# Performance work log

Hardware: AMD Instinct MI355X
Metric: run time of the kernel (lower is better)

## Reference

```python
import jax, jax.numpy as jnp
from jax import lax
import numpy as np

D_MODEL = 1024
BATCH = 2
SEQ = 8192
DEPTH = 1
DEC_BATCH = 8
DEC_SEQ = 32
PAST_LEN = 4096

CHUNK = 64
Q_BLOCK = 128
H_A = 8
NOPE = 64
ROPE = 32
DV = 64
Q_RANK = 384
KV_RANK = 256
ROPE_BASE = 10000.0
H_B = 8
D_HB = 64
D_FF = 2816
CONV_W = 3
EPS = 1e-6
NEG = -1e30
MLA_SCALE = (NOPE + ROPE) ** -0.5
SB_SCALE = D_HB ** -0.5
IN_SPLITS = [int(v) for v in np.cumsum([Q_RANK, KV_RANK, ROPE, H_B * D_HB, H_B * D_HB, H_B * D_HB, D_MODEL])]
N_IN = Q_RANK + KV_RANK + ROPE + 3 * H_B * D_HB + 2 * D_MODEL


def rms_norm(x, g):
    xf = x.astype(jnp.float32)
    y = xf * lax.rsqrt(jnp.mean(xf * xf, axis=-1, keepdims=True) + EPS)
    return (y * g.astype(jnp.float32)).astype(x.dtype)


def rope_tables(pos, dtype):
    inv = ROPE_BASE ** (-jnp.arange(0, ROPE, 2, dtype=jnp.float32) / ROPE)
    ang = pos.astype(jnp.float32)[:, None] * inv[None, :]
    return jnp.cos(ang).astype(dtype), jnp.sin(ang).astype(dtype)


def apply_rope(x, cos, sin):
    x1, x2 = x[..., :ROPE // 2], x[..., ROPE // 2:]
    return jnp.concatenate([x1 * cos - x2 * sin, x2 * cos + x1 * sin], axis=-1)


def mixer_inputs(h, pos, w_in, g_q_lat, w_uq, g_kv_lat):
    B, T, _ = h.shape
    p = h @ w_in
    q_lat, c_kv, k_r, q_b, k_b, v_b, g_a, g_b = jnp.split(p, IN_SPLITS, axis=-1)
    q = (rms_norm(q_lat, g_q_lat) @ w_uq).reshape(B, T, H_A, NOPE + ROPE)
    cos, sin = rope_tables(pos, h.dtype)
    q_nope = q[..., :NOPE]
    q_rope = apply_rope(q[..., NOPE:], cos[:, None, :], sin[:, None, :])
    k_rope = apply_rope(k_r, cos, sin)
    c_kv = rms_norm(c_kv, g_kv_lat)
    shp = (B, T, H_B, D_HB)
    return (q_nope, q_rope, c_kv, k_rope, q_b.reshape(shp), k_b.reshape(shp), v_b.reshape(shp),
            jax.nn.sigmoid(g_a), jax.nn.sigmoid(g_b))


def expand_latent(c_kv, w_uk, w_uv):
    B, S, _ = c_kv.shape
    return (c_kv @ w_uk).reshape(B, S, H_A, NOPE), (c_kv @ w_uv).reshape(B, S, H_A, DV)


def mla_attend(q_nope, q_rope, qpos, k_nope, k_rope, v, kpos):
    s = (jnp.einsum('bqhd,bshd->bhqs', q_nope, k_nope)
         + jnp.einsum('bqhr,bsr->bhqs', q_rope, k_rope)).astype(jnp.float32) * MLA_SCALE
    mask = (kpos[None, :] // CHUNK) <= (qpos[:, None] // CHUNK)
    p = jax.nn.softmax(jnp.where(mask, s, NEG), axis=-1)
    return jnp.einsum('bhqs,bshd->bqhd', p.astype(v.dtype), v)


def sb_attend(q, qpos, k, v, kpos):
    z = jnp.einsum('bqhd,bshd->bhqs', q, k).astype(jnp.float32) * SB_SCALE
    mask = kpos[None, :] < qpos[:, None]
    sp = jnp.where(mask, jax.nn.softplus(z), 0.0)
    later = lax.cumsum(sp, axis=3, reverse=True) - sp
    a = jnp.where(mask, jnp.exp(jax.nn.log_sigmoid(z) - later), 0.0)
    return jnp.einsum('bhqs,bshd->bqhd', a.astype(v.dtype), v)


def sweep_query_blocks(attend, qs, qpos, kvs, kpos):
    B, T = qs[0].shape[:2]
    nb = T // Q_BLOCK
    qs_b = tuple(jnp.moveaxis(q.reshape((B, nb, Q_BLOCK) + q.shape[2:]), 1, 0) for q in qs)
    qpos_b = qpos.reshape(nb, Q_BLOCK)

    def body(args):
        return attend(*args[:-1], args[-1], *kvs, kpos)

    out = lax.map(body, qs_b + (qpos_b,))
    return jnp.moveaxis(out, 0, 1).reshape((B, T) + out.shape[3:])


def conv_ffn(h, conv_state, w_up, conv_w, conv_b, w_down):
    T = h.shape[1]
    u = h @ w_up
    u_ext = jnp.concatenate([conv_state, u], axis=1)
    y = conv_b
    for i in range(CONV_W):
        y = y + conv_w[i] * u_ext[:, i:i + T]
    a, b = jnp.split(y, 2, axis=-1)
    return (jax.nn.gelu(a, approximate=True) * b) @ w_down, u_ext[:, T:]


def encoder_layer(x, c, pos, past, w_ada, b_ada, g_pre_mix, g_post_mix, g_pre_ffn, g_post_ffn,
                  w_in, g_q_lat, w_uq, g_kv_lat, w_uk, w_uv, w_proj_a, w_proj_b, w_out,
                  w_up, conv_w, conv_b, w_down):
    B, T, _ = x.shape
    ada = jax.nn.silu(c) @ w_ada + b_ada
    sh1, sc1, gt1, sh2, sc2, gt2 = [a[:, None, :] for a in jnp.split(ada, 6, axis=-1)]
    h = rms_norm(x, g_pre_mix) * (1 + sc1) + sh1
    q_nope, q_rope, c_kv, k_rope, q_b, k_b, v_b, g_a, g_b = mixer_inputs(h, pos, w_in, g_q_lat, w_uq, g_kv_lat)
    if past is None:
        k_nope, v_a = expand_latent(c_kv, w_uk, w_uv)
        o_a = sweep_query_blocks(mla_attend, (q_nope, q_rope), pos, (k_nope, k_rope, v_a), pos)
        o_b = sweep_query_blocks(sb_attend, (q_b,), pos, (k_b, v_b), pos)
        conv_state = jnp.zeros((B, CONV_W - 1, 2 * D_FF), x.dtype)
    else:
        past_ckv, past_krope, past_k, past_v, conv_state = past
        kpos = jnp.arange(past_ckv.shape[1] + T, dtype=jnp.int32)
        k_nope, v_a = expand_latent(jnp.concatenate([past_ckv, c_kv], axis=1), w_uk, w_uv)
        o_a = mla_attend(q_nope, q_rope, pos, k_nope, jnp.concatenate([past_krope, k_rope], axis=1), v_a, kpos)
        o_b = sb_attend(q_b, pos, jnp.concatenate([past_k, k_b], axis=1),
                        jnp.concatenate([past_v, v_b], axis=1), kpos)
    merged = (g_a * (o_a.reshape(B, T, H_A * DV) @ w_proj_a)
              + g_b * (o_b.reshape(B, T, H_B * D_HB) @ w_proj_b))
    x = x + gt1 * rms_norm(merged @ w_out, g_post_mix)
    h2 = rms_norm(x, g_pre_ffn) * (1 + sc2) + sh2
    f, new_conv = conv_ffn(h2, conv_state, w_up, conv_w, conv_b, w_down)
    x = x + gt2 * rms_norm(f, g_post_ffn)
    return x, (c_kv, k_rope, k_b, v_b, new_conv)


def setup_inputs(seed: int = 0) -> dict:
    key = jax.random.key(seed)
    ks = iter(jax.random.split(key, 40))
    nrm = lambda shape, s=1.0: jax.random.normal(next(ks), shape, jnp.float32) * s
    gain = lambda n: 1.0 + nrm((DEPTH, n), 0.05)
    L = DEPTH
    return {
        "x_prompt": nrm((BATCH, SEQ, D_MODEL)),
        "x_sample": nrm((DEC_BATCH, DEC_SEQ, D_MODEL)),
        "cache_mla_ckv": nrm((L, DEC_BATCH, PAST_LEN, KV_RANK)),
        "cache_mla_krope": nrm((L, DEC_BATCH, PAST_LEN, ROPE)),
        "cache_sb_k": nrm((L, DEC_BATCH, PAST_LEN, H_B, D_HB)),
        "cache_sb_v": nrm((L, DEC_BATCH, PAST_LEN, H_B, D_HB)),
        "state_ffn_conv": nrm((L, DEC_BATCH, CONV_W - 1, 2 * D_FF)),
        "c_prompt": nrm((BATCH, D_MODEL)),
        "c_sample": nrm((DEC_BATCH, D_MODEL)),
        "w_ada": nrm((L, D_MODEL, 6 * D_MODEL), D_MODEL ** -0.5),
        "b_ada": nrm((L, 6 * D_MODEL), 0.01),
        "g_pre_mix": gain(D_MODEL),
        "g_post_mix": gain(D_MODEL),
        "g_pre_ffn": gain(D_MODEL),
        "g_post_ffn": gain(D_MODEL),
        "w_in": nrm((L, D_MODEL, N_IN), D_MODEL ** -0.5),
        "g_q_lat": gain(Q_RANK),
        "w_uq": nrm((L, Q_RANK, H_A * (NOPE + ROPE)), Q_RANK ** -0.5),
        "g_kv_lat": gain(KV_RANK),
        "w_uk": nrm((L, KV_RANK, H_A * NOPE), KV_RANK ** -0.5),
        "w_uv": nrm((L, KV_RANK, H_A * DV), KV_RANK ** -0.5),
        "w_proj_a": nrm((L, H_A * DV, D_MODEL), (H_A * DV) ** -0.5),
        "w_proj_b": nrm((L, H_B * D_HB, D_MODEL), (H_B * D_HB) ** -0.5),
        "w_out": nrm((L, D_MODEL, D_MODEL), D_MODEL ** -0.5),
        "w_up": nrm((L, D_MODEL, 2 * D_FF), D_MODEL ** -0.5),
        "conv_w": nrm((L, CONV_W, 2 * D_FF), CONV_W ** -0.5),
        "conv_b": nrm((L, 2 * D_FF), 0.01),
        "w_down": nrm((L, D_FF, D_MODEL), D_FF ** -0.5),
    }


def reference(x_prompt, x_sample, cache_mla_ckv, cache_mla_krope, cache_sb_k, cache_sb_v, state_ffn_conv,
              c_prompt, c_sample, w_ada, b_ada, g_pre_mix, g_post_mix, g_pre_ffn, g_post_ffn,
              w_in, g_q_lat, w_uq, g_kv_lat, w_uk, w_uv, w_proj_a, w_proj_b, w_out,
              w_up, conv_w, conv_b, w_down):
    past_len = cache_mla_ckv.shape[2]
    pos_p = jnp.arange(x_prompt.shape[1], dtype=jnp.int32)
    pos_s = past_len + jnp.arange(x_sample.shape[1], dtype=jnp.int32)
    xp, xs = x_prompt, x_sample
    st_p = [[] for _ in range(5)]
    st_s = [[] for _ in range(5)]
    for l in range(DEPTH):
        w = (w_ada[l], b_ada[l], g_pre_mix[l], g_post_mix[l], g_pre_ffn[l], g_post_ffn[l],
             w_in[l], g_q_lat[l], w_uq[l], g_kv_lat[l], w_uk[l], w_uv[l], w_proj_a[l], w_proj_b[l], w_out[l],
             w_up[l], conv_w[l], conv_b[l], w_down[l])
        xp, sp = encoder_layer(xp, c_prompt, pos_p, None, *w)
        past = (cache_mla_ckv[l], cache_mla_krope[l], cache_sb_k[l], cache_sb_v[l], state_ffn_conv[l])
        xs, ss = encoder_layer(xs, c_sample, pos_s, past, *w)
        for i in range(5):
            st_p[i].append(sp[i])
            st_s[i].append(ss[i])
    p_ckv, p_kr, p_k, p_v, p_conv = [jnp.stack(a, axis=0) for a in st_p]
    s_ckv, s_kr, s_k, s_v, s_conv = [jnp.stack(a, axis=0) for a in st_s]
    return (xp, xs, p_ckv, p_kr, p_k, p_v, p_conv, s_ckv, s_kr, s_k, s_v, s_conv)
```

## Files before the change

kernel.hip:

```cpp
#include <hip/hip_runtime.h>
#include <hip/hip_cooperative_groups.h>
#include <stdint.h>
#include <stdio.h>
#include <string.h>
namespace cg = cooperative_groups;

typedef unsigned short bf16_t;
typedef short bf16x8 __attribute__((ext_vector_type(8)));
typedef short s16x4 __attribute__((ext_vector_type(4)));
typedef float f32x2 __attribute__((ext_vector_type(2)));
typedef float f32x4 __attribute__((ext_vector_type(4)));
typedef float f32x16 __attribute__((ext_vector_type(16)));
typedef unsigned u32x2 __attribute__((ext_vector_type(2)));
typedef unsigned u32x4 __attribute__((ext_vector_type(4)));
typedef __bf16 bf2_t __attribute__((ext_vector_type(2)));
#define DI __device__ __forceinline__

constexpr int DM = 1024, TP = 8192, MP = 16384, MS = 256, MT = 16640, PAST = 4096, SKEYS = 4128, SKP = 4160;
constexpr int KVROWS = MP + 8 * SKEYS;
constexpr int KVROWS_PAD = KVROWS + 64;
constexpr int DFF = 2816, DFF2 = 5632;
constexpr float EPS = 1e-6f;
constexpr float LOG2E = 1.4426950408889634f, LN2 = 0.6931471805599453f;
constexpr int NTHREADS = 512;
constexpr int LDS_BYTES = 131072 + 8192;
constexpr long O_Y = 0, O_CKV_P = 17039360, O_KR_P = 21233664, O_SBK_P = 21757952, O_SBV_P = 30146560, O_CONV_P = 38535168,
               O_CKV_S = 38557696, O_KR_S = 38623232, O_SBK_S = 38631424, O_SBV_S = 38762496, O_CONV_S = 38893568;

struct TJob { const float* src; const float* kscale; bf16_t* dst; int lds, coff, ldd, Klen, Nlen, zero, tile0, pad; };
constexpr int NTJ = 22;

struct Params {
    const float *x_p, *x_s, *c_ckv, *c_kr, *c_sbk, *c_sbv, *c_conv, *c_p, *c_s;
    const float *w_ada, *b_ada, *g_pre_mix, *g_post_mix, *g_pre_ffn, *g_post_ffn, *g_kv, *conv_w, *conv_b;
    float* out;
    bf16_t *WupT, *WdownT, *WinT, *WgT, *WuqT, *WukvT, *WpaT, *WpbT, *WoutT;
    float* ropeT; float* ada; unsigned* ctr; unsigned* bar;
    bf16_t *h, *o, *qlat, *latent, *krope, *kb, *vbT_p, *vbT_s, *qb, *q, *kva, *vaT_p, *vaT_s, *gates, *merged, *m2, *h2, *u, *g, *f;
    TJob tj[NTJ]; int ntj_tiles; int phase_lo, phase_hi, pad0;
};

#define LAS __attribute__((address_space(3)))
typedef const Params __attribute__((address_space(4))) * KP;
DI KP kparams() { KP p = (KP)__builtin_amdgcn_kernarg_segment_ptr(); asm volatile("" : "+s"(p)); return p; }
DI int otid() { int t = threadIdx.x; asm volatile("" : "+v"(t)); return t; }
DI int obid() { int b = blockIdx.x; asm volatile("" : "+s"(b)); return b; }
DI int ogrid() { int g = gridDim.x; asm volatile("" : "+s"(g)); return g; }
DI unsigned pk2(float a, float b) { f32x2 f = {a, b}; bf2_t r = __builtin_convertvector(f, bf2_t); return __builtin_bit_cast(unsigned, r); }
DI float bf_lo(unsigned u) { return __uint_as_float(u << 16); }
DI float bf_hi(unsigned u) { return __uint_as_float(u & 0xffff0000u); }
DI int kvrow_of(int row) { if (row < MP) return row; const int r = row - MP; return MP + (r >> 5) * SKEYS + PAST + (r & 31); }
DI int pos_of(int row) { return row < MP ? (row & (TP - 1)) : PAST + ((row - MP) & 31); }
DI int ada_b(int row) { return row < MP ? (row >> 13) : 2 + ((row - MP) >> 5); }
DI float sigmoidf_(float x) { return 1.0f / (1.0f + __expf(-x)); }

constexpr int BM = 256, BK = 64, HALF = 128, HT = HALF * BK;
DI int lds_byte(int r, int c) { int st = (r >> 4) * 2 + (c >> 5), rr = r & 15, cc = c & 31, ob = rr * 64 + cc * 2; return st * 1024 + (ob ^ (((ob >> 9) & 1) << 5)); }
DI void stage_rc(int b, int& R, int& C) { int st = b / 1024, sb = b % 1024, swz = sb ^ (((sb >> 9) & 1) << 5); R = (st >> 1) * 16 + swz / 64; C = (st & 1) * 32 + (swz % 64) / 2; }

enum { E_INPROJ = 0, E_GATE, E_UQ, E_UKV, E_PROJA, E_PROJB, E_PLAIN, E_UP };
struct GemmDesc { const bf16_t* A; const bf16_t* Bt; bf16_t* C; int lda, ldb, ldc, K, nM, nN, epi, start; };

constexpr int HTB = HT * 2;
#define SA(b, h) (((b) * 2 + (h)) * HTB)
#define SB(b, h) ((4 + (b) * 2 + (h)) * HTB)
#define STAGE(bufoff, gbase, voff) do { _Pragma("unroll") for (int _i = 0; _i < 2; ++_i) \
    __builtin_amdgcn_global_load_lds((const unsigned*)((const char*)(gbase) + (voff)[_i]), (LAS unsigned*)(ldsl + (bufoff) + ldsw + _i * 8192), 16, 0, 0); } while (0)
#define LDA(dst, b, h) do { _Pragma("unroll") for (int m = 0; m < 4; ++m) _Pragma("unroll") for (int k = 0; k < 2; ++k) dst[m][k] = *(const LAS bf16x8*)(ldsl + SA(b, h) + aoff + m * 2048 + k * 1024); } while (0)
#define LDB(dst, b, h) do { _Pragma("unroll") for (int n = 0; n < 2; ++n) _Pragma("unroll") for (int k = 0; k < 2; ++k) dst[n][k] = *(const LAS bf16x8*)(ldsl + SB(b, h) + boff + n * 2048 + k * 1024); } while (0)
#define MMA(ai, bj, At, Bt_) do { __builtin_amdgcn_s_setprio(1); _Pragma("unroll") for (int m = 0; m < 4; ++m) _Pragma("unroll") for (int n = 0; n < 2; ++n) _Pragma("unroll") for (int k = 0; k < 2; ++k) \
      acc[ai][bj][m][n] = __builtin_amdgcn_mfma_f32_16x16x32_bf16(Bt_[n][k], At[m][k], acc[ai][bj][m][n], 0, 0, 0); \
    __builtin_amdgcn_s_setprio(0); } while (0)
#define WAIT_V(n) asm volatile("s_waitcnt vmcnt(" #n ")" ::: "memory")
#define WAIT_L(n) asm volatile("s_waitcnt lgkmcnt(" #n ")" ::: "memory")
#define BAR __builtin_amdgcn_s_barrier()
#define SCHED __builtin_amdgcn_sched_barrier(0)
#define ZERO_ACC do { _Pragma("unroll") for (int a_ = 0; a_ < 2; ++a_) _Pragma("unroll") for (int b_ = 0; b_ < 2; ++b_) _Pragma("unroll") for (int m_ = 0; m_ < 4; ++m_) _Pragma("unroll") for (int n_ = 0; n_ < 2; ++n_) \
    acc[a_][b_][m_][n_] = (f32x4){0.f, 0.f, 0.f, 0.f}; } while (0)

#define EPI_ROWS for (int ai = 0; ai < 2; ++ai) for (int m = 0; m < 4; ++m, ({ asm volatile("" ::: "memory"); }))
#define EPI_COLS for (int bj = 0; bj < 2; ++bj) for (int n = 0; n < 2; ++n)

DI float dpp_xor1(float x) { return __int_as_float(__builtin_amdgcn_mov_dpp(__float_as_int(x), 0xB1, 0xF, 0xF, true)); }
DI float dpp_xor2(float x) { return __int_as_float(__builtin_amdgcn_mov_dpp(__float_as_int(x), 0x4E, 0xF, 0xF, true)); }
DI f32x4 quad_transpose(f32x4 v, int i) {
    { const float a = (i & 1) ? v[0] : v[1], c = (i & 1) ? v[2] : v[3]; const float ra = dpp_xor1(a), rc = dpp_xor1(c);
      if (i & 1) { v[0] = ra; v[2] = rc; } else { v[1] = ra; v[3] = rc; } }
    { const float a = (i & 2) ? v[0] : v[2], c = (i & 2) ? v[1] : v[3]; const float ra = dpp_xor2(a), rc = dpp_xor2(c);
      if (i & 2) { v[0] = ra; v[1] = rc; } else { v[2] = ra; v[3] = rc; } }
    return v;
}
DI void store_bf4(bf16_t* p, f32x4 v) { u32x2 w; w.x = pk2(v[0], v[1]); w.y = pk2(v[2], v[3]); *(u32x2*)p = w; }

DI int unit_at(int k, int bid, int G, int nM, int nN, int start) {
    if (G != 256) { const int u = (bid + G - (start % G)) % G + k * G; return u < nM * nN ? u : -1; }
    const int x = bid & 7, l = ((bid >> 3) + start) & 31, cnt = nM >> 3, mainn = cnt * nN, j = l + 32 * k;
    if (j < mainn) { const int pn = j / cnt, rm = j - pn * cnt; return (x + 8 * rm) * nN + pn; }
    const int idx = x + 8 * (j - mainn);
    if (idx < (nM & 7) * nN) return (8 * cnt + idx / nN) * nN + idx % nN;
    return -1;
}

DI void gemm_run(const GemmDesc& d, char* lds) {
    LAS char* ldsl = (LAS char*)lds;
    float* xl = (float*)(lds + 131072);
    float* xp = (float*)(lds + 131072 + 4096);
    const int G = ogrid(), bid_ = obid(), first = unit_at(0, bid_, G, d.nM, d.nN, d.start);
// ... 158 lines not shown
#pragma unroll
                    EPI_COLS { const int c = cbase - 512 + bj * 128 + n * 16; const f32x4 vtr = quad_transpose(acc[ai][bj][m][n], qi);
                        if (row4 < KVROWS) store_bf4(vt + (long)(c + qi) * ldv, vtr); }
                } }
        } break;
        case E_PROJA: case E_PROJB: {
            const int goff = d.epi == E_PROJA ? 0 : 1024;
#pragma unroll
            EPI_ROWS { const int row = rbase + ai * 128 + m * 16;
#pragma unroll
                EPI_COLS { const int c = cbase + bj * 128 + n * 16; const u32x2 gw = *(const u32x2*)(P->gates + (long)row * 2048 + goff + c);
                    f32x4 gv = {bf_lo(gw.x), bf_hi(gw.x), bf_lo(gw.y), bf_hi(gw.y)}; f32x4 v = acc[ai][bj][m][n] * gv;
                    bf16_t* dst = P->merged + (long)row * 1024 + c;
                    if (d.epi == E_PROJB) { const u32x2 pw = *(const u32x2*)dst; f32x4 pv = {bf_lo(pw.x), bf_hi(pw.x), bf_lo(pw.y), bf_hi(pw.y)}; v += pv; }
                    store_bf4(dst, v); } }
        } break;
        case E_PLAIN: {
#pragma unroll
            EPI_ROWS { const int row = rbase + ai * 128 + m * 16;
#pragma unroll
                EPI_COLS store_bf4(d.C + (long)row * d.ldc + (cbase + bj * 128 + n * 16), acc[ai][bj][m][n]); }
        } break;
        case E_UP: {
#pragma unroll
            EPI_ROWS { const int row = rbase + ai * 128 + m * 16;
                float* cf = nullptr;
                if (row < MP) { const int t = row & (TP - 1); if (t >= TP - 2) cf = P->out + O_CONV_P + (long)((row >> 13) * 2 + (t - (TP - 2))) * DFF2; }
                else { const int r = row - MP, t = r & 31; if (t >= 30) cf = P->out + O_CONV_S + (long)((r >> 5) * 2 + (t - 30)) * DFF2; }
#pragma unroll
                EPI_COLS { const int c = cbase + bj * 128 + n * 16; store_bf4(P->u + (long)row * DFF2 + c, acc[ai][bj][m][n]);
                    if (cf) *(f32x4*)(cf + c) = acc[ai][bj][m][n]; } }
        } break;
        }
        }
        if (!has_next) break;
        ZERO_ACC;
        u = un; cA = nA; cB = nB; ++kun;
        if (wr == 1) BAR;
    }
    WAIT_V(0);
    BAR;
}

#define MFMA32(a, b, c) __builtin_amdgcn_mfma_f32_32x32x16_bf16((a), (b), (c), 0, 0, 0)
template <int KIND, int KSTEPS  >
DI void gemm_small(KP P, const bf16_t* A, int lda, const bf16_t* Bt, int ldb, int N, bf16_t* C, int ldc, char* lds) {
    const int tid = otid(), lane = tid & 63, w = tid >> 6, r = lane & 31, hh = lane >> 5, G = ogrid();
    const int ntask = 8 * (N >> 5);
    float* part = (float*)lds;
    for (int task = obid(); task < ntask; task += G) {
        const int cb = (task & 7) + 8 * (task >> 6), rb = (task >> 3) & 7, row0 = MP + rb * 32, col0 = cb * 32;
#pragma unroll
        for (int pass = 0; pass < (KIND == 2 ? 2 : 1); ++pass) {
            const bf16_t* ap = A + pass * 512 + (long)(row0 + r) * lda + w * (KSTEPS * 16) + 8 * hh;
// ... 241 lines not shown
                a0 += sc[k] * wv[j]; a1 += sc[1024 + k] * wv[j]; a2 += sc[2048 + k] * wv[j]; a3 += sc[3072 + k] * wv[j]; a4 += sc[4096 + k] * wv[j];
                a5 += sc[5120 + k] * wv[j]; a6 += sc[6144 + k] * wv[j]; a7 += sc[7168 + k] * wv[j]; a8 += sc[8192 + k] * wv[j]; a9 += sc[9216 + k] * wv[j]; }
        }
        float* rr = red + w * 640 + lane;
        rr[0] = a0; rr[64] = a1; rr[128] = a2; rr[192] = a3; rr[256] = a4; rr[320] = a5; rr[384] = a6; rr[448] = a7; rr[512] = a8; rr[576] = a9;
        __syncthreads();
        for (int i = tid; i < 640; i += NTHREADS) { float s = 0.f; for (int ww = 0; ww < 8; ++ww) s += red[ww * 640 + i];
            const int bb = i >> 6, l = i & 63; P->ada[bb * 6144 + item * 64 + l] = s + P->b_ada[item * 64 + l]; }
        __syncthreads();
    }
    {
        float* tile = (float*)lds;
        for (int it = (bid + 96) % G; it < P->ntj_tiles; it += G) {
            int j = 0;
#pragma unroll 1
            for (int q = 1; q < P->pad0; ++q) if (it >= P->tj[q].tile0) j = q;
            TJob J; J.src = P->tj[j].src; J.kscale = P->tj[j].kscale; J.dst = P->tj[j].dst; J.lds = P->tj[j].lds; J.coff = P->tj[j].coff; J.ldd = P->tj[j].ldd;
            J.Klen = P->tj[j].Klen; J.Nlen = P->tj[j].Nlen; J.zero = P->tj[j].zero; J.tile0 = P->tj[j].tile0;
            const int lt = it - J.tile0, nk = J.Klen >> 6, tk = lt % nk, tn = lt / nk, k0 = tk * 64, n0 = tn * 256;
            f32x4 lv[8];
#pragma unroll
            for (int r = 0; r < 8; ++r) { const int e = tid + r * NTHREADS, kk = e >> 6, n4 = (e & 63) * 4;
                lv[r] = (f32x4){0.f, 0.f, 0.f, 0.f};
                if (!J.zero && n0 + n4 < J.Nlen) lv[r] = *(const f32x4*)(J.src + (long)(k0 + kk) * J.lds + J.coff + n0 + n4); }
#pragma unroll
            for (int r = 0; r < 8; ++r) { const int e = tid + r * NTHREADS, kk = e >> 6, n4 = (e & 63) * 4;
                f32x4 v = lv[r]; if (J.kscale) v *= J.kscale[k0 + kk];
                float* tp = tile + kk * 257 + n4; tp[0] = v[0]; tp[1] = v[1]; tp[2] = v[2]; tp[3] = v[3]; }
            __syncthreads();
#pragma unroll
            for (int r = 0; r < 4; ++r) { const int e = tid + r * NTHREADS, nn = e >> 3, kc = (e & 7) * 8;
                if (n0 + nn < J.Nlen) { const float* tp = tile + kc * 257 + nn; u32x4 o;
                    o.x = pk2(tp[0], tp[257]); o.y = pk2(tp[2 * 257], tp[3 * 257]); o.z = pk2(tp[4 * 257], tp[5 * 257]); o.w = pk2(tp[6 * 257], tp[7 * 257]);
                    *(u32x4*)(J.dst + (long)(n0 + nn) * J.ldd + k0 + kc) = o; } }
            __syncthreads();
        }
    }
    const long gt = (long)bid * NTHREADS + tid, gn = (long)G * NTHREADS;
    for (long i0 = gt; i0 < 8L * PAST * 64; i0 += 4 * gn) { f32x4 v[4];
#pragma unroll
        for (int r = 0; r < 4; ++r) { const long i = i0 + r * gn; if (i < 8L * PAST * 64) v[r] = *(const f32x4*)(P->c_ckv + i * 4); }
#pragma unroll
        for (int r = 0; r < 4; ++r) { const long i = i0 + r * gn; if (i < 8L * PAST * 64) { const long row = i >> 6; const int c = (int)(i & 63) * 4; const int bb = (int)(row >> 12), sq = (int)(row & 4095);
            store_bf4(P->latent + (long)(MP + bb * SKEYS + sq) * 256 + c, v[r]); } } }
    for (long i0 = gt; i0 < 8L * PAST * 8; i0 += 4 * gn) { f32x4 v[4];
#pragma unroll
        for (int r = 0; r < 4; ++r) { const long i = i0 + r * gn; if (i < 8L * PAST * 8) v[r] = *(const f32x4*)(P->c_kr + i * 4); }
// ... 54 lines not shown
            const f32x4 g = *(const f32x4*)(P->g_pre_ffn + c), sh = *(const f32x4*)(ad + 3072 + c), scl = *(const f32x4*)(ad + 4096 + c);
            store_bf4(P->h2 + (long)row * DM + c, mv[i] * rstd2 * g * (1.0f + scl) + sh); }
    }
}

DI void phase_final(KP P) {
    const int tid_ = otid(), lane = tid_ & 63, gw = obid() * 8 + (tid_ >> 6), nw = ogrid() * 8;
    for (int row = gw; row < MT; row += nw) {
        const float* ad = P->ada + ada_b(row) * 6144;
        f32x4 fv[4]; float s = 0.f;
#pragma unroll
        for (int i = 0; i < 4; ++i) { const u32x2 wv = *(const u32x2*)(P->f + (long)row * DM + i * 256 + lane * 4);
            fv[i] = (f32x4){bf_lo(wv.x), bf_hi(wv.x), bf_lo(wv.y), bf_hi(wv.y)}; s += fv[i][0] * fv[i][0] + fv[i][1] * fv[i][1] + fv[i][2] * fv[i][2] + fv[i][3] * fv[i][3]; }
#pragma unroll
        for (int o = 1; o < 64; o <<= 1) s += __shfl_xor(s, o);
        const float rstd = rsqrtf(s * (1.0f / DM) + EPS);
#pragma unroll
        for (int i = 0; i < 4; ++i) { const int c = i * 256 + lane * 4; float* yp = P->out + O_Y + (long)row * DM + c;
            const f32x4 xv = *(const f32x4*)yp, g = *(const f32x4*)(P->g_post_ffn + c), gt = *(const f32x4*)(ad + 5120 + c);
            *(f32x4*)yp = xv + gt * (fv[i] * rstd * g); }
    }
}

DI float gelu_tanh(float a) { const float t = 0.7978845608028654f * (a + 0.044715f * a * a * a); const float e = __expf(2.0f * t); return 0.5f * a * (2.0f - 2.0f / (1.0f + e)); }

DI void phase_conv(KP P) {
    const long gt = (long)obid() * NTHREADS + otid(), gn = (long)ogrid() * NTHREADS;
    for (long i = gt; i < (long)(MT / 8) * 352; i += gn) {
        const int rg = (int)(i / 352), c = (int)(i % 352) * 8, row0 = rg * 8;
        int t0, bs = -1; if (row0 < MP) t0 = row0 & (TP - 1); else { t0 = (row0 - MP) & 31; bs = (row0 - MP) >> 5; }
        u32x4 ua[10], ub[10];
#pragma unroll
        for (int r = 0; r < 10; ++r) { const int rr = (t0 == 0 && r < 2) ? row0 : row0 + r - 2;
            ua[r] = *(const u32x4*)(P->u + (long)rr * DFF2 + c); ub[r] = *(const u32x4*)(P->u + (long)rr * DFF2 + DFF + c); }
        float wa[3][8], wb[3][8], ba[8], bb[8];
#pragma unroll
        for (int tap = 0; tap < 3; ++tap) { const f32x4 x0 = *(const f32x4*)(P->conv_w + tap * DFF2 + c), x1 = *(const f32x4*)(P->conv_w + tap * DFF2 + c + 4);
            const f32x4 y0 = *(const f32x4*)(P->conv_w + tap * DFF2 + DFF + c), y1 = *(const f32x4*)(P->conv_w + tap * DFF2 + DFF + c + 4);
#pragma unroll
            for (int e = 0; e < 4; ++e) { wa[tap][e] = x0[e]; wa[tap][4 + e] = x1[e]; wb[tap][e] = y0[e]; wb[tap][4 + e] = y1[e]; } }
        { const f32x4 x0 = *(const f32x4*)(P->conv_b + c), x1 = *(const f32x4*)(P->conv_b + c + 4), y0 = *(const f32x4*)(P->conv_b + DFF + c), y1 = *(const f32x4*)(P->conv_b + DFF + c + 4);
#pragma unroll
          for (int e = 0; e < 4; ++e) { ba[e] = x0[e]; ba[4 + e] = x1[e]; bb[e] = y0[e]; bb[4 + e] = y1[e]; } }
        float ha[2][8], hb[2][8];
#pragma unroll
        for (int r = 0; r < 2; ++r)
#pragma unroll
            for (int e = 0; e < 4; ++e) { ha[r][2 * e] = bf_lo(ua[r][e]); ha[r][2 * e + 1] = bf_hi(ua[r][e]); hb[r][2 * e] = bf_lo(ub[r][e]); hb[r][2 * e + 1] = bf_hi(ub[r][e]); }
        if (t0 == 0) {
            if (bs >= 0) {
#pragma unroll
                for (int r = 0; r < 2; ++r) { const float* sp = P->c_conv + (long)(bs * 2 + r) * DFF2 + c;
#pragma unroll
                    for (int e = 0; e < 8; ++e) { ha[r][e] = sp[e]; hb[r][e] = sp[DFF + e]; } }
            } else {
#pragma unroll
                for (int r = 0; r < 2; ++r)
#pragma unroll
                    for (int e = 0; e < 8; ++e) { ha[r][e] = 0.f; hb[r][e] = 0.f; }
            }
        }
        float pa2[8], pa1[8], pb2[8], pb1[8];
#pragma unroll
        for (int e = 0; e < 8; ++e) { pa2[e] = ha[0][e]; pa1[e] = ha[1][e]; pb2[e] = hb[0][e]; pb1[e] = hb[1][e]; }
#pragma unroll
        for (int r = 0; r < 8; ++r) {
            float ca[8], cb[8];
#pragma unroll
            for (int e = 0; e < 4; ++e) { ca[2 * e] = bf_lo(ua[r + 2][e]); ca[2 * e + 1] = bf_hi(ua[r + 2][e]); cb[2 * e] = bf_lo(ub[r + 2][e]); cb[2 * e + 1] = bf_hi(ub[r + 2][e]); }
            u32x4 ov;
#pragma unroll
            for (int e = 0; e < 4; ++e) {
                const float ya0 = ba[2 * e] + wa[0][2 * e] * pa2[2 * e] + wa[1][2 * e] * pa1[2 * e] + wa[2][2 * e] * ca[2 * e];
                const float ya1 = ba[2 * e + 1] + wa[0][2 * e + 1] * pa2[2 * e + 1] + wa[1][2 * e + 1] * pa1[2 * e + 1] + wa[2][2 * e + 1] * ca[2 * e + 1];
                const float yb0 = bb[2 * e] + wb[0][2 * e] * pb2[2 * e] + wb[1][2 * e] * pb1[2 * e] + wb[2][2 * e] * cb[2 * e];
                const float yb1 = bb[2 * e + 1] + wb[0][2 * e + 1] * pb2[2 * e + 1] + wb[1][2 * e + 1] * pb1[2 * e + 1] + wb[2][2 * e + 1] * cb[2 * e + 1];
                ov[e] = pk2(gelu_tanh(ya0) * yb0, gelu_tanh(ya1) * yb1); }
            *(u32x4*)(P->g + (long)(row0 + r) * DFF + c) = ov;
#pragma unroll
            for (int e = 0; e < 8; ++e) { pa2[e] = pa1[e]; pa1[e] = ca[e]; pb2[e] = pb1[e]; pb1[e] = cb[e]; }
        }
    }
}

#define XB_TMO      128
#define XB_XCNT(j)  (256  + 64 * (j))
#define XB_XSUB(j)  (1280 + 64 * (j))
#define XB_XGEN(j)  (2304 + 64 * (j))
#define XB_TOP      3328
#define XB_TOPGEN   3392
#define XCD_BAR_WORDS 3456
#define XB_SPIN_CAP (1u << 18)
DI unsigned xb_ld(unsigned* p)              { return __hip_atomic_load(p, __ATOMIC_RELAXED, __HIP_MEMORY_SCOPE_AGENT); }
DI unsigned xb_add(unsigned* p, unsigned v) { return __hip_atomic_fetch_add(p, v, __ATOMIC_RELAXED, __HIP_MEMORY_SCOPE_AGENT); }
DI unsigned xb_xcc_id() { return (unsigned)__builtin_amdgcn_s_getreg((3 << 11) | 20) & 0xFu; }
#define XB_SPIN(cond, bar) do { unsigned _sp = 0; while (cond) { __builtin_amdgcn_s_sleep(1); \
    if ((++_sp & 255u) == 0u) { if (xb_ld(&(bar)[XB_TMO])) break; if (_sp > XB_SPIN_CAP) { atomicAdd(&(bar)[XB_TMO], 1u); break; } } } } while (0)
DI void xcd_barrier_complete(unsigned* bar, unsigned x, unsigned& nloc, unsigned& nx) {
    const unsigned G = gridDim.x;
    unsigned sum, cnt, mine, sp = 0u;
    for (;;) {
        sum = 0u; cnt = 0u; mine = 0u;
#pragma unroll
        for (unsigned j = 0; j < 16; ++j) { const unsigned c = xb_ld(&bar[XB_XCNT(j)]); sum += c; cnt += (c > 0u) ? 1u : 0u; mine = (j == x) ? c : mine; }
// ... 48 lines not shown
#ifdef PROBE_P0
    __syncthreads(); phase0(kparams(), lds);
#endif
#ifdef PROBE_SYNC
    for (int i = 0; i < 24; ++i) grid_barrier(lds);
#endif
    SYNC(0);
    PH(1) phase_h(kparams());
#ifdef PROBE_ROWS
    phase_h(kparams());
#endif
    SYNC(1);
    for (int ph = 2; ph <= 12; ++ph) {
        if (ph == 4) { PH(4) attn_phase(kparams(), lds, 0);
#ifdef PROBE_ATTN2
            __syncthreads(); attn_phase(kparams(), lds, 1);
#endif
            SYNC(4); continue; }
        if (ph == 8) { PH(8) phase_mid(kparams());
#ifdef PROBE_ROWS
            phase_mid(kparams());
#endif
            SYNC(8); continue; }
        if (ph == 10) { PH(10) phase_conv(kparams());
#ifdef PROBE_CONV
            phase_conv(kparams());
#endif
            SYNC(10); continue; }
        if (ph == 12) { PH(12) phase_final(kparams()); continue; }
        if (lo <= ph && ph < hi) {
            const int npass = (ph == 3 || ph == 6) ? 2 : 1;
            for (int pass = 0; pass < npass; ++pass) {
                GemmDesc d; d.C = nullptr; d.ldc = 0; d.start = 0; KP P = kparams();
                switch (ph) {
                case 2: d.A = P->h; d.lda = DM; d.Bt = P->WinT; d.ldb = DM; d.K = DM; d.nM = 65; d.nN = 9; d.epi = E_INPROJ; break;
                case 3: if (pass == 0) { d.A = P->qlat; d.lda = 384; d.Bt = P->WuqT; d.ldb = 384; d.K = 384; d.nM = 65; d.nN = 3; d.epi = E_UQ; }
                        else { d.A = P->latent; d.lda = 256; d.Bt = P->WukvT; d.ldb = 256; d.K = 256; d.nM = 193; d.nN = 4; d.epi = E_UKV; d.start = 195; } break;
                case 5: d.A = P->h; d.lda = DM; d.Bt = P->WgT; d.ldb = DM; d.K = DM; d.nM = 64; d.nN = 8; d.epi = E_GATE; break;
                case 6: d.A = P->o + pass * 512; d.lda = DM; d.Bt = pass ? P->WpbT : P->WpaT; d.ldb = 512; d.K = 512; d.nM = 64; d.nN = 4; d.epi = pass ? E_PROJB : E_PROJA; break;
                case 7: d.A = P->merged; d.lda = DM; d.Bt = P->WoutT; d.ldb = DM; d.K = DM; d.nM = 64; d.nN = 4; d.epi = E_PLAIN; d.C = P->m2; d.ldc = DM; break;
                case 9: d.A = P->h2; d.lda = DM; d.Bt = P->WupT; d.ldb = DM; d.K = DM; d.nM = 65; d.nN = 22; d.epi = E_UP; break;
                default: d.A = P->g; d.lda = DFF; d.Bt = P->WdownT; d.ldb = DFF; d.K = DFF; d.nM = 64; d.nN = 4; d.epi = E_PLAIN; d.C = P->f; d.ldc = DM; break;
                }
                gemm_run(d, lds);
#ifdef PROBE_GEMM2
                if (ph == PROBE_GEMM2 && !(ph == 6 && pass == 0)) { __syncthreads(); if (ph == 6) { GemmDesc d0 = d; d0.A = P->o; d0.Bt = P->WpaT; d0.epi = E_PROJA; gemm_run(d0, lds); } gemm_run(d, lds); }
#endif
            }
        }
        if (lo <= ph && ph < hi) {
// ... 36 lines not shown
    P.WuqT = (bf16_t*)(ws + bump(off, (size_t)768 * 384 * 2));
    P.WukvT = (bf16_t*)(ws + bump(off, (size_t)1024 * 256 * 2));
    P.WpaT = (bf16_t*)(ws + bump(off, (size_t)1024 * 512 * 2));
    P.WpbT = (bf16_t*)(ws + bump(off, (size_t)1024 * 512 * 2));
    P.WoutT = (bf16_t*)(ws + bump(off, (size_t)1024 * 1024 * 2));
    const size_t o_kva = off;
    P.kva = (bf16_t*)(ws + bump(off, (size_t)KVROWS_PAD * 512 * 2));
    P.vaT_p = (bf16_t*)(ws + bump(off, (size_t)2 * 512 * TP * 2));
    P.vaT_s = (bf16_t*)(ws + bump(off, (size_t)8 * 512 * SKP * 2));
    const size_t o_kb = off;
    P.kb = (bf16_t*)(ws + bump(off, (size_t)KVROWS_PAD * 512 * 2));
    const size_t o_vbT = off;
    P.vbT_p = (bf16_t*)(ws + bump(off, (size_t)2 * 512 * TP * 2));
    P.vbT_s = (bf16_t*)(ws + bump(off, (size_t)8 * 512 * SKP * 2));
    const size_t o_kr = off;
    P.krope = (bf16_t*)(ws + bump(off, (size_t)KVROWS_PAD * 32 * 2));
    P.qb = (bf16_t*)(ws + bump(off, (size_t)MT * 512 * 2));
    P.q = (bf16_t*)(ws + bump(off, (size_t)MT * 768 * 2));
    P.latent = (bf16_t*)(ws + bump(off, (size_t)KVROWS_PAD * 256 * 2));
    size_t need = off;
    P.gates = (bf16_t*)(ws + o_kva);
    P.merged = (bf16_t*)(ws + o_kb);
    P.m2 = (bf16_t*)(ws + o_vbT);
    P.u = (bf16_t*)(ws + R0);
    const size_t o_g = R0 + (size_t)MT * DFF2 * 2;
    P.g = (bf16_t*)(ws + o_g);
    P.f = (bf16_t*)(ws + R0);
    size_t o_h2 = o_kr > o_g ? o_kr : o_g;
    P.h2 = (bf16_t*)(ws + o_h2);
    if (o_g + (size_t)MT * DFF * 2 > need) need = o_g + (size_t)MT * DFF * 2;
    if (o_h2 + (size_t)MT * DM * 2 > need) need = o_h2 + (size_t)MT * DM * 2;
    P.h = (bf16_t*)d_out;
    P.o = (bf16_t*)d_out + (size_t)MT * DM;
    P.qlat = P.o;
    if (need > ws_size) { fprintf(stderr, "workspace too small: need %zu have %zu\n", need, ws_size); return; }

    int nj = 0, tiles = 0;
    auto job = [&](const float* src, int lds, int coff, bf16_t* dst, int ldd, int Klen, int Nlen, const float* ks, int zero) {
        TJob& J = P.tj[nj++]; J.src = src; J.kscale = ks; J.dst = dst; J.lds = lds; J.coff = coff; J.ldd = ldd; J.Klen = Klen; J.Nlen = Nlen; J.zero = zero; J.tile0 = tiles; J.pad = 0;
        tiles += (Klen / 64) * ((Nlen + 255) / 256); };
    job(w_up, DFF2, 0, P.WupT, DM, DM, DFF2, nullptr, 0);
    job(w_down, DM, 0, P.WdownT, DFF, DFF, DM, nullptr, 0);
    job(w_in, 4256, 0, P.WinT, DM, DM, 384, nullptr, 0);
    job(w_in, 4256, 640, P.WinT + (size_t)384 * DM, DM, DM, 32, nullptr, 0);
    job(w_in, 4256, 0, P.WinT + (size_t)416 * DM, DM, DM, 96, nullptr, 1);
    job(w_in, 4256, 384, P.WinT + (size_t)512 * DM, DM, DM, 256, nullptr, 0);
    job(w_in, 4256, 672, P.WinT + (size_t)768 * DM, DM, DM, 1536, nullptr, 0);
    job(w_in, 4256, 2208, P.WgT, DM, DM, 2048, nullptr, 0);
    job(w_uq, 768, 0, P.WuqT, 384, 384, 768, g_q, 0);
    job(w_uk, 512, 0, P.WukvT, 256, 256, 512, nullptr, 0);
    job(w_uv, 512, 0, P.WukvT + (size_t)512 * 256, 256, 256, 512, nullptr, 0);
    job(w_pa, DM, 0, P.WpaT, 512, 512, DM, nullptr, 0);
    job(w_pb, DM, 0, P.WpbT, 512, 512, DM, nullptr, 0);
    job(w_out, DM, 0, P.WoutT, DM, DM, DM, nullptr, 0);
    P.ntj_tiles = tiles; P.pad0 = nj;
    P.phase_lo = 0; P.phase_hi = 13;

    static int grid_blocks = 0;
    if (!grid_blocks) {
        (void)hipFuncSetAttribute((const void*)fwd_megakernel, hipFuncAttributeMaxDynamicSharedMemorySize, LDS_BYTES);
        int dev = 0, cus = 0, per_cu = 0;
        (void)hipGetDevice(&dev);
        (void)hipDeviceGetAttribute(&cus, hipDeviceAttributeMultiprocessorCount, dev);
        (void)hipOccupancyMaxActiveBlocksPerMultiprocessor(&per_cu, fwd_megakernel, NTHREADS, LDS_BYTES);
// ... 9 lines not shown
```

Baseline: 1.331 ms.

## Fuse causal depthwise conv and gelu gating into up-projection GEMM epilogue

Reorders the w_up columns so each 256-wide output tile holds matching gate and value halves. The up-projection epilogue can then apply the width-3 causal depthwise conv, using DPP row rotations to fetch the previous rows, and the gelu-times-value product directly. This writes g instead of the full u tensor for prompt rows. Tile-boundary rows and the sample rows go through a small fix-up phase, which uses saved boundary rows in a new ub buffer. Sigmoid and gelu also move to exp2/rcp intrinsics. The change adds epilogue register and LDS pressure and complex boundary handling, and it rearranges the workspace layout.

```diff
diff --git a/kernel.hip b/kernel.hip
--- a/kernel.hip
+++ b/kernel.hip
@@ -36,7 +36,7 @@
     float* out;
     bf16_t *WupT, *WdownT, *WinT, *WgT, *WuqT, *WukvT, *WpaT, *WpbT, *WoutT;
     float* ropeT; float* ada; unsigned* ctr; unsigned* bar;
-    bf16_t *h, *o, *qlat, *latent, *krope, *kb, *vbT_p, *vbT_s, *qb, *q, *kva, *vaT_p, *vaT_s, *gates, *merged, *m2, *h2, *u, *g, *f;
+    bf16_t *h, *o, *qlat, *latent, *krope, *kb, *vbT_p, *vbT_s, *qb, *q, *kva, *vaT_p, *vaT_s, *gates, *merged, *m2, *h2, *u, *g, *f, *ub;
     TJob tj[NTJ]; int ntj_tiles; int phase_lo, phase_hi, pad0;
 };
 
@@ -52,7 +52,7 @@
 DI int kvrow_of(int row) { if (row < MP) return row; const int r = row - MP; return MP + (r >> 5) * SKEYS + PAST + (r & 31); }
 DI int pos_of(int row) { return row < MP ? (row & (TP - 1)) : PAST + ((row - MP) & 31); }
 DI int ada_b(int row) { return row < MP ? (row >> 13) : 2 + ((row - MP) >> 5); }
-DI float sigmoidf_(float x) { return 1.0f / (1.0f + __expf(-x)); }
+DI float sigmoidf_(float x) { return __builtin_amdgcn_rcpf(1.0f + __builtin_amdgcn_exp2f(-1.4426950408889634f * x)); }
 
 constexpr int BM = 256, BK = 64, HALF = 128, HT = HALF * BK;
 DI int lds_byte(int r, int c) { int st = (r >> 4) * 2 + (c >> 5), rr = r & 15, cc = c & 31, ob = rr * 64 + cc * 2; return st * 1024 + (ob ^ (((ob >> 9) & 1) << 5)); }
@@ -83,6 +83,12 @@
 
 DI float dpp_xor1(float x) { return __int_as_float(__builtin_amdgcn_mov_dpp(__float_as_int(x), 0xB1, 0xF, 0xF, true)); }
 DI float dpp_xor2(float x) { return __int_as_float(__builtin_amdgcn_mov_dpp(__float_as_int(x), 0x4E, 0xF, 0xF, true)); }
+DI float gelu_tanh(float a) { const float a2 = a * a; const float q = a * __builtin_fmaf(0.10294324f, a2, 2.3022082f);
+    const float e = __builtin_amdgcn_exp2f(q); const float r = __builtin_amdgcn_rcpf(1.0f + e); return __builtin_fmaf(-a, r, a); }
+DI float dpp_ror1(float x) { return __int_as_float(__builtin_amdgcn_mov_dpp(__float_as_int(x), 0x121, 0xF, 0xF, true)); }
+DI float dpp_ror2(float x) { return __int_as_float(__builtin_amdgcn_mov_dpp(__float_as_int(x), 0x122, 0xF, 0xF, true)); }
+DI f32x4 ror1_4(f32x4 v) { return (f32x4){dpp_ror1(v[0]), dpp_ror1(v[1]), dpp_ror1(v[2]), dpp_ror1(v[3])}; }
+DI f32x4 ror2_4(f32x4 v) { return (f32x4){dpp_ror2(v[0]), dpp_ror2(v[1]), dpp_ror2(v[2]), dpp_ror2(v[3])}; }
 DI f32x4 quad_transpose(f32x4 v, int i) {
     { const float a = (i & 1) ? v[0] : v[1], c = (i & 1) ? v[2] : v[3]; const float ra = dpp_xor1(a), rc = dpp_xor1(c);
       if (i & 1) { v[0] = ra; v[2] = rc; } else { v[1] = ra; v[3] = rc; } }
@@ -287,14 +293,47 @@
                 EPI_COLS store_bf4(d.C + (long)row * d.ldc + (cbase + bj * 128 + n * 16), acc[ai][bj][m][n]); }
         } break;
         case E_UP: {
-#pragma unroll
-            EPI_ROWS { const int row = rbase + ai * 128 + m * 16;
-                float* cf = nullptr;
-                if (row < MP) { const int t = row & (TP - 1); if (t >= TP - 2) cf = P->out + O_CONV_P + (long)((row >> 13) * 2 + (t - (TP - 2))) * DFF2; }
-                else { const int r = row - MP, t = r & 31; if (t >= 30) cf = P->out + O_CONV_S + (long)((r >> 5) * 2 + (t - 30)) * DFF2; }
-#pragma unroll
-                EPI_COLS { const int c = cbase + bj * 128 + n * 16; store_bf4(P->u + (long)row * DFF2 + c, acc[ai][bj][m][n]);
-                    if (cf) *(f32x4*)(cf + c) = acc[ai][bj][m][n]; } }
+            const int jc0 = pn * 128 + wc * 32 + fq * 4;
+            if (pm != 64) {
+                const int tq_ = otid(), arr = tq_ >> 6, c2 = (tq_ & 63) * 2, hfb = arr >> 2, kk = arr & 3;
+                const float* src = (kk < 3 ? P->conv_w + kk * DFF2 : P->conv_b) + hfb * DFF + pn * 128 + c2;
+                *(f32x2*)(xp + arr * 128 + c2) = *(const f32x2*)src;
+                WAIT_L(0); BAR; asm volatile("" ::: "memory");
+            }
+            if (pm == 64) {
+#pragma unroll
+                EPI_ROWS { const int row = rbase + ai * 128 + m * 16, r = row - MP, t = r & 31;
+                    float* cf = t >= 30 ? P->out + O_CONV_S + (long)((r >> 5) * 2 + (t - 30)) * DFF2 : nullptr;
+#pragma unroll
+                    EPI_COLS { const int c = (bj ? DFF : 0) + jc0 + n * 16; store_bf4(P->u + (long)r * DFF2 + c, acc[ai][bj][m][n]); if (cf) *(f32x4*)(cf + c) = acc[ai][bj][m][n]; } }
+            } else {
+#pragma unroll
+                for (int ai = 0; ai < 2; ++ai)
+#pragma unroll
+                    for (int n = 0; n < 2; ++n) {
+                        const int ca = jc0 + n * 16;
+                        f32x4 pa1 = {0.f, 0.f, 0.f, 0.f}, pa2 = pa1, pb1 = pa1, pb2 = pa1;
+#pragma unroll
+                        for (int m = 0; m < 4; ++m) {
+                            const int row = rbase + ai * 128 + m * 16;
+                            const f32x4 va = acc[ai][0][m][n], vb = acc[ai][1][m][n];
+                            const f32x4 ra1 = ror1_4(va), ra2 = ror2_4(va), rb1 = ror1_4(vb), rb2 = ror2_4(vb);
+                            const f32x4 p1a = fr >= 1 ? ra1 : pa1, p2a = fr >= 2 ? ra2 : pa2, p1b = fr >= 1 ? rb1 : pb1, p2b = fr >= 2 ? rb2 : pb2;
+                            const float* wl = xp + (ca - pn * 128);
+                            f32x4 ya = *(const f32x4*)(wl + 3 * 128) + *(const f32x4*)(wl) * p2a; ya += *(const f32x4*)(wl + 128) * p1a; ya += *(const f32x4*)(wl + 2 * 128) * va;
+                            f32x4 yb = *(const f32x4*)(wl + 7 * 128) + *(const f32x4*)(wl + 4 * 128) * p2b; yb += *(const f32x4*)(wl + 5 * 128) * p1b; yb += *(const f32x4*)(wl + 6 * 128) * vb;
+                            const f32x4 g4 = {gelu_tanh(ya[0]) * yb[0], gelu_tanh(ya[1]) * yb[1], gelu_tanh(ya[2]) * yb[2], gelu_tanh(ya[3]) * yb[3]};
+                            if (!(m == 0 && fr < 2)) store_bf4(P->g + (long)row * DFF + ca, g4);
+                            const int blk = row >> 6;
+                            if (m == 0 && fr < 2) { bf16_t* up = P->ub + (long)(blk * 4 + 2 + fr) * DFF2 + ca; store_bf4(up, va); store_bf4(up + DFF, vb); }
+                            if (m == 3 && fr >= 14) { bf16_t* up = P->ub + (long)(blk * 4 + (fr - 14)) * DFF2 + ca; store_bf4(up, va); store_bf4(up + DFF, vb);
+                                const int t = row & (TP - 1);
+                                if (t >= TP - 2) { float* cf = P->out + O_CONV_P + (long)((row >> 13) * 2 + (t - (TP - 2))) * DFF2 + ca; *(f32x4*)cf = va; *(f32x4*)(cf + DFF) = vb; } }
+                            pa1 = ra1; pa2 = ra2; pb1 = rb1; pb2 = rb2;
+                            asm volatile("" ::: "memory");
+                        }
+                    }
+            }
         } break;
         }
         }
@@ -582,7 +621,9 @@
 #pragma unroll
             for (int r = 0; r < 8; ++r) { const int e = tid + r * NTHREADS, kk = e >> 6, n4 = (e & 63) * 4;
                 lv[r] = (f32x4){0.f, 0.f, 0.f, 0.f};
-                if (!J.zero && n0 + n4 < J.Nlen) lv[r] = *(const f32x4*)(J.src + (long)(k0 + kk) * J.lds + J.coff + n0 + n4); }
+                if (J.zero == 2) { const int nn_ = n0 + n4, sc_ = (nn_ >> 8) * 128 + (nn_ & 127) + ((nn_ >> 7) & 1) * DFF;
+                    lv[r] = *(const f32x4*)(J.src + (long)(k0 + kk) * J.lds + sc_); }
+                else if (!J.zero && n0 + n4 < J.Nlen) lv[r] = *(const f32x4*)(J.src + (long)(k0 + kk) * J.lds + J.coff + n0 + n4); }
 #pragma unroll
             for (int r = 0; r < 8; ++r) { const int e = tid + r * NTHREADS, kk = e >> 6, n4 = (e & 63) * 4;
                 f32x4 v = lv[r]; if (J.kscale) v *= J.kscale[k0 + kk];
@@ -683,64 +724,45 @@
     }
 }
 
-DI float gelu_tanh(float a) { const float t = 0.7978845608028654f * (a + 0.044715f * a * a * a); const float e = __expf(2.0f * t); return 0.5f * a * (2.0f - 2.0f / (1.0f + e)); }
-
-DI void phase_conv(KP P) {
+
+DI void load8(const bf16_t* p, float (&o)[8]) { const u32x4 w = *(const u32x4*)p;
+#pragma unroll
+    for (int e = 0; e < 4; ++e) { o[2 * e] = bf_lo(w[e]); o[2 * e + 1] = bf_hi(w[e]); } }
+DI void phase_convfix(KP P) {
     const long gt = (long)obid() * NTHREADS + otid(), gn = (long)ogrid() * NTHREADS;
-    for (long i = gt; i < (long)(MT / 8) * 352; i += gn) {
-        const int rg = (int)(i / 352), c = (int)(i % 352) * 8, row0 = rg * 8;
-        int t0, bs = -1; if (row0 < MP) t0 = row0 & (TP - 1); else { t0 = (row0 - MP) & 31; bs = (row0 - MP) >> 5; }
-        u32x4 ua[10], ub[10];
-#pragma unroll
-        for (int r = 0; r < 10; ++r) { const int rr = (t0 == 0 && r < 2) ? row0 : row0 + r - 2;
-            ua[r] = *(const u32x4*)(P->u + (long)rr * DFF2 + c); ub[r] = *(const u32x4*)(P->u + (long)rr * DFF2 + DFF + c); }
-        float wa[3][8], wb[3][8], ba[8], bb[8];
-#pragma unroll
-        for (int tap = 0; tap < 3; ++tap) { const f32x4 x0 = *(const f32x4*)(P->conv_w + tap * DFF2 + c), x1 = *(const f32x4*)(P->conv_w + tap * DFF2 + c + 4);
-            const f32x4 y0 = *(const f32x4*)(P->conv_w + tap * DFF2 + DFF + c), y1 = *(const f32x4*)(P->conv_w + tap * DFF2 + DFF + c + 4);
-#pragma unroll
-            for (int e = 0; e < 4; ++e) { wa[tap][e] = x0[e]; wa[tap][4 + e] = x1[e]; wb[tap][e] = y0[e]; wb[tap][4 + e] = y1[e]; } }
-        { const f32x4 x0 = *(const f32x4*)(P->conv_b + c), x1 = *(const f32x4*)(P->conv_b + c + 4), y0 = *(const f32x4*)(P->conv_b + DFF + c), y1 = *(const f32x4*)(P->conv_b + DFF + c + 4);
-#pragma unroll
-          for (int e = 0; e < 4; ++e) { ba[e] = x0[e]; ba[4 + e] = x1[e]; bb[e] = y0[e]; bb[4 + e] = y1[e]; } }
-        float ha[2][8], hb[2][8];
-#pragma unroll
-        for (int r = 0; r < 2; ++r)
-#pragma unroll
-            for (int e = 0; e < 4; ++e) { ha[r][2 * e] = bf_lo(ua[r][e]); ha[r][2 * e + 1] = bf_hi(ua[r][e]); hb[r][2 * e] = bf_lo(ub[r][e]); hb[r][2 * e + 1] = bf_hi(ub[r][e]); }
-        if (t0 == 0) {
-            if (bs >= 0) {
-#pragma unroll
-                for (int r = 0; r < 2; ++r) { const float* sp = P->c_conv + (long)(bs * 2 + r) * DFF2 + c;
-#pragma unroll
-                    for (int e = 0; e < 8; ++e) { ha[r][e] = sp[e]; hb[r][e] = sp[DFF + e]; } }
-            } else {
-#pragma unroll
-                for (int r = 0; r < 2; ++r)
-#pragma unroll
-                    for (int e = 0; e < 8; ++e) { ha[r][e] = 0.f; hb[r][e] = 0.f; }
+    for (long i = gt; i < 768L * 352; i += gn) {
+        const int ri = (int)(i / 352), c = (int)(i % 352) * 8;
+        float u0[2][8], u1[2][8], u2[2][8];
+        long grow;
+        if (ri < 512) {
+            const int B = ri >> 1, rsel = ri & 1; const bool first = ((B * 64) & (TP - 1)) == 0; grow = (long)B * 64 + rsel;
+            const bf16_t* cur = P->ub + (long)(B * 4) * DFF2 + c; const bf16_t* prv = P->ub + (long)((B > 0 ? B - 1 : 0) * 4) * DFF2 + c;
+#pragma unroll
+            for (int hf = 0; hf < 2; ++hf) {
+                load8(cur + (long)(2 + rsel) * DFF2 + hf * DFF, u2[hf]);
+                if (rsel == 0) { if (first) { for (int e = 0; e < 8; ++e) { u1[hf][e] = 0.f; u0[hf][e] = 0.f; } } else { load8(prv + (long)1 * DFF2 + hf * DFF, u1[hf]); load8(prv + hf * DFF, u0[hf]); } }
+                else { load8(cur + (long)2 * DFF2 + hf * DFF, u1[hf]); if (first) { for (int e = 0; e < 8; ++e) u0[hf][e] = 0.f; } else load8(prv + (long)1 * DFF2 + hf * DFF, u0[hf]); }
             }
-        }
-        float pa2[8], pa1[8], pb2[8], pb1[8];
-#pragma unroll
-        for (int e = 0; e < 8; ++e) { pa2[e] = ha[0][e]; pa1[e] = ha[1][e]; pb2[e] = hb[0][e]; pb1[e] = hb[1][e]; }
-#pragma unroll
-        for (int r = 0; r < 8; ++r) {
-            float ca[8], cb[8];
-#pragma unroll
-            for (int e = 0; e < 4; ++e) { ca[2 * e] = bf_lo(ua[r + 2][e]); ca[2 * e + 1] = bf_hi(ua[r + 2][e]); cb[2 * e] = bf_lo(ub[r + 2][e]); cb[2 * e + 1] = bf_hi(ub[r + 2][e]); }
-            u32x4 ov;
-#pragma unroll
-            for (int e = 0; e < 4; ++e) {
-                const float ya0 = ba[2 * e] + wa[0][2 * e] * pa2[2 * e] + wa[1][2 * e] * pa1[2 * e] + wa[2][2 * e] * ca[2 * e];
-                const float ya1 = ba[2 * e + 1] + wa[0][2 * e + 1] * pa2[2 * e + 1] + wa[1][2 * e + 1] * pa1[2 * e + 1] + wa[2][2 * e + 1] * ca[2 * e + 1];
-                const float yb0 = bb[2 * e] + wb[0][2 * e] * pb2[2 * e] + wb[1][2 * e] * pb1[2 * e] + wb[2][2 * e] * cb[2 * e];
-                const float yb1 = bb[2 * e + 1] + wb[0][2 * e + 1] * pb2[2 * e + 1] + wb[1][2 * e + 1] * pb1[2 * e + 1] + wb[2][2 * e + 1] * cb[2 * e + 1];
-                ov[e] = pk2(gelu_tanh(ya0) * yb0, gelu_tanh(ya1) * yb1); }
-            *(u32x4*)(P->g + (long)(row0 + r) * DFF + c) = ov;
-#pragma unroll
-            for (int e = 0; e < 8; ++e) { pa2[e] = pa1[e]; pa1[e] = ca[e]; pb2[e] = pb1[e]; pb1[e] = cb[e]; }
-        }
+        } else {
+            const int r = ri - 512, t = r & 31, bs = r >> 5; grow = (long)MP + r;
+            const float* st = P->c_conv + (long)bs * 2 * DFF2 + c;
+#pragma unroll
+            for (int hf = 0; hf < 2; ++hf) {
+                load8(P->u + (long)r * DFF2 + hf * DFF + c, u2[hf]);
+                if (t >= 1) load8(P->u + (long)(r - 1) * DFF2 + hf * DFF + c, u1[hf]); else { for (int e = 0; e < 8; ++e) u1[hf][e] = st[DFF2 + hf * DFF + e]; }
+                if (t >= 2) load8(P->u + (long)(r - 2) * DFF2 + hf * DFF + c, u0[hf]); else { for (int e = 0; e < 8; ++e) u0[hf][e] = st[(long)t * DFF2 + hf * DFF + e]; }
+            }
+        }
+        float y[2][8];
+#pragma unroll
+        for (int hf = 0; hf < 2; ++hf)
+#pragma unroll
+            for (int e = 0; e < 8; ++e) { const int cc = hf * DFF + c + e;
+                y[hf][e] = P->conv_b[cc] + P->conv_w[cc] * u0[hf][e] + P->conv_w[DFF2 + cc] * u1[hf][e] + P->conv_w[2 * DFF2 + cc] * u2[hf][e]; }
+        u32x4 ov;
+#pragma unroll
+        for (int e = 0; e < 4; ++e) ov[e] = pk2(gelu_tanh(y[0][2 * e]) * y[1][2 * e], gelu_tanh(y[0][2 * e + 1]) * y[1][2 * e + 1]);
+        *(u32x4*)(P->g + grow * DFF + c) = ov;
     }
 }
 
@@ -835,10 +857,8 @@
             phase_mid(kparams());
 #endif
             SYNC(8); continue; }
-        if (ph == 10) { PH(10) phase_conv(kparams());
-#ifdef PROBE_CONV
-            phase_conv(kparams());
-#endif
+        if (ph == 10) { PH(10) phase_convfix(kparams());
+
             SYNC(10); continue; }
         if (ph == 12) { PH(12) phase_final(kparams()); continue; }
         if (lo <= ph && ph < hi) {
@@ -921,13 +941,13 @@
     P.gates = (bf16_t*)(ws + o_kva);
     P.merged = (bf16_t*)(ws + o_kb);
     P.m2 = (bf16_t*)(ws + o_vbT);
-    P.u = (bf16_t*)(ws + R0);
     const size_t o_g = R0 + (size_t)MT * DFF2 * 2;
-    P.g = (bf16_t*)(ws + o_g);
-    P.f = (bf16_t*)(ws + R0);
+    P.g = (bf16_t*)(ws + R0);
+    P.f = (bf16_t*)(ws + R0 + (size_t)100 * 1024 * 1024);
+    P.ub = (bf16_t*)(ws + R0 + (size_t)140 * 1024 * 1024);
+    P.u = (bf16_t*)(ws + R0 + (size_t)155 * 1024 * 1024);
     size_t o_h2 = o_kr > o_g ? o_kr : o_g;
     P.h2 = (bf16_t*)(ws + o_h2);
-    if (o_g + (size_t)MT * DFF * 2 > need) need = o_g + (size_t)MT * DFF * 2;
     if (o_h2 + (size_t)MT * DM * 2 > need) need = o_h2 + (size_t)MT * DM * 2;
     P.h = (bf16_t*)d_out;
     P.o = (bf16_t*)d_out + (size_t)MT * DM;
@@ -938,7 +958,7 @@
     auto job = [&](const float* src, int lds, int coff, bf16_t* dst, int ldd, int Klen, int Nlen, const float* ks, int zero) {
         TJob& J = P.tj[nj++]; J.src = src; J.kscale = ks; J.dst = dst; J.lds = lds; J.coff = coff; J.ldd = ldd; J.Klen = Klen; J.Nlen = Nlen; J.zero = zero; J.tile0 = tiles; J.pad = 0;
         tiles += (Klen / 64) * ((Nlen + 255) / 256); };
-    job(w_up, DFF2, 0, P.WupT, DM, DM, DFF2, nullptr, 0);
+    job(w_up, DFF2, 0, P.WupT, DM, DM, DFF2, nullptr, 2);
     job(w_down, DM, 0, P.WdownT, DFF, DFF, DM, nullptr, 0);
     job(w_in, 4256, 0, P.WinT, DM, DM, 384, nullptr, 0);
     job(w_in, 4256, 640, P.WinT + (size_t)384 * DM, DM, DM, 32, nullptr, 0);
```

After: 1.259 ms. 1.06x faster.
